# Kernel tuning notes

Hardware: AMD Instinct MI355X
Metric: run time of the kernel (lower is better)

The kernel has to match this reference:

```python
"""Bidirectional hybrid encoder block: Griffin-style gated parallel merge of an HGRN2 bidirectional gated linear recurrence and a QK-normalised GQA with 2-D axial rotary positions, between a macaron pair of half-step SwiGLU FFNs. 16 learned meta tokens are prepended before the first layer and dropped at the end.

Inputs: x (BATCH, SEQ, D_MODEL) float32 plus the learned parameters built in setup_inputs().
Output: (BATCH, SEQ, D_MODEL).
"""
import jax, jax.numpy as jnp
from jax import lax

D_MODEL = 1024
BATCH = 1
SEQ = 16384
DEPTH = 1

N_META = 16
GRID_W = 64
CHUNK = 128
Q_BLOCK = 128
EPS = 1e-6
HG_HEADS = 4
HG_K = 128
HG_V = 128
HG_KW = HG_HEADS * HG_K
HG_VW = HG_HEADS * HG_V
AT_HEADS = 8
AT_KV_HEADS = 2
AT_HD = 64
AT_GROUP = AT_HEADS // AT_KV_HEADS
AT_W = AT_HEADS * AT_HD
AT_KVW = AT_KV_HEADS * AT_HD
ROPE_THETA = 10000.0
ROPE_AXIS = AT_HD // 2
D_FF = 2816
IN_SIZES = (HG_KW, HG_VW, HG_KW, HG_KW, HG_VW, AT_W, AT_KVW, AT_KVW, D_MODEL, D_MODEL)
D_IN = sum(IN_SIZES)


def rms_norm(x, w):
    xf = x.astype(jnp.float32)
    y = xf * lax.rsqrt(jnp.mean(xf * xf, axis=-1, keepdims=True) + EPS)
    return (y * w.astype(jnp.float32)).astype(x.dtype)


def swiglu(x, w_gate, w_up, w_down):
    return (jax.nn.silu(x @ w_gate) * (x @ w_up)) @ w_down


def split_cols(z, sizes):
    outs = []
    start = 0
    for s in sizes:
        outs.append(z[..., start:start + s])
        start += s
    return outs


def axial_rope_tables(n_real):
    rows = n_real // GRID_W
    row = jnp.repeat(jnp.arange(rows, dtype=jnp.float32), GRID_W)
    col = jnp.tile(jnp.arange(GRID_W, dtype=jnp.float32), rows)
    zeros = jnp.zeros((N_META,), jnp.float32)
    row = jnp.concatenate([zeros, row])
    col = jnp.concatenate([zeros, col])
    inv = ROPE_THETA ** (-jnp.arange(0, ROPE_AXIS, 2, dtype=jnp.float32) / ROPE_AXIS)
    ang = jnp.concatenate([row[:, None] * inv, col[:, None] * inv], axis=-1)
    return jnp.cos(ang), jnp.sin(ang)


def apply_rope(x, cos, sin):
    xf = x.astype(jnp.float32).reshape(x.shape[:-1] + (AT_HD // 2, 2))
    x1, x2 = xf[..., 0], xf[..., 1]
    c = cos[None, :, None, :]
    s = sin[None, :, None, :]
    out = jnp.stack([x1 * c - x2 * s, x1 * s + x2 * c], axis=-1).reshape(x.shape)
    return out.astype(x.dtype)


def attend(qb, k, v):
    s = jnp.einsum('bkgqd,bksd->bkgqs', qb, k, preferred_element_type=jnp.float32) * (AT_HD ** -0.5)
    p = jax.nn.softmax(s, axis=-1)
    return jnp.einsum('bkgqs,bksd->bkgqd', p.astype(v.dtype), v)


def axial_gqa(zq, zk, zv, q_norm_w, k_norm_w, cos, sin):
    B, L, _ = zq.shape
    q = rms_norm(zq.reshape(B, L, AT_HEADS, AT_HD), q_norm_w)
    k = rms_norm(zk.reshape(B, L, AT_KV_HEADS, AT_HD), k_norm_w)
    v = zv.reshape(B, L, AT_KV_HEADS, AT_HD)
    q = apply_rope(q, cos, sin)
    k = apply_rope(k, cos, sin)
    q = q.transpose(0, 2, 1, 3).reshape(B, AT_KV_HEADS, AT_GROUP, L, AT_HD)
    k = k.transpose(0, 2, 1, 3)
    v = v.transpose(0, 2, 1, 3)
    n_real = L - N_META
    n_blk = n_real // Q_BLOCK
    o_meta = attend(q[:, :, :, :N_META], k, v)
    q_real = jnp.moveaxis(q[:, :, :, N_META:].reshape(B, AT_KV_HEADS, AT_GROUP, n_blk, Q_BLOCK, AT_HD), 3, 0)
    o_real = lax.map(lambda qb: attend(qb, k, v), q_real)
    o_real = jnp.moveaxis(o_real, 0, 3).reshape(B, AT_KV_HEADS, AT_GROUP, n_real, AT_HD)
    o = jnp.concatenate([o_meta, o_real], axis=3)
    return o.transpose(0, 3, 1, 2, 4).reshape(B, L, AT_W)


def gla_chunked(q, k, v, logf):
    B, T, H, K = q.shape
    n = T // CHUNK
    def to_chunks(a):
        return a.reshape(B, n, CHUNK, H, a.shape[-1]).transpose(1, 0, 3, 2, 4)
    mask = jnp.tril(jnp.ones((CHUNK, CHUNK), dtype=bool))

    def step(S, xs):
        qc, kc, vc, lc = xs
        b = jnp.cumsum(lc, axis=2)
        o_inter = jnp.einsum('bhck,bhkv->bhcv', qc * jnp.exp(b), S)
        diff = jnp.where(mask[None, None, :, :, None], b[:, :, :, None, :] - b[:, :, None, :, :], -jnp.inf)
        attn = jnp.einsum('bhtk,bhsk,bhtsk->bhts', qc, kc, jnp.exp(diff))
        o_intra = jnp.einsum('bhts,bhsv->bhtv', attn, vc)
        b_last = b[:, :, -1:, :]
        S_new = jnp.exp(b_last[:, :, 0, :])[..., None] * S + jnp.einsum('bhsk,bhsv->bhkv', kc * jnp.exp(b_last - b), vc)
        return S_new, o_inter + o_intra

    S0 = jnp.zeros((B, H, K, v.shape[-1]), jnp.float32)
    _, o = lax.scan(step, S0, (to_chunks(q), to_chunks(k), to_chunks(v), to_chunks(logf)))
    return o.transpose(1, 0, 3, 2, 4).reshape(B, T, H, v.shape[-1])


def hgrn2_bidir(zq, zi, zf_f, zf_b, zg, lb_f, lb_b, out_norm_w):
    B, L, _ = zq.shape
    q = jax.nn.silu(zq.astype(jnp.float32)).reshape(B, L, HG_HEADS, HG_K)
    v = zi.astype(jnp.float32).reshape(B, L, HG_HEADS, HG_V)

    def gates(zf, lb):
        lb = lb.reshape(HG_HEADS, HG_K)
        kk = (1.0 - lb) * jax.nn.sigmoid(-zf.astype(jnp.float32).reshape(B, L, HG_HEADS, HG_K))
        return kk, jnp.log1p(-kk)

    k_f, lf_f = gates(zf_f, lb_f)
    k_b, lf_b = gates(zf_b, lb_b)
    n_pad = CHUNK - N_META
    pad = lambda a: jnp.pad(a, ((0, 0), (n_pad, 0), (0, 0), (0, 0)))
    flip = lambda a: jnp.flip(a, axis=1)
    q_p, v_p = pad(q), pad(v)
    o_fwd = gla_chunked(q_p, pad(k_f), v_p, pad(lf_f))
    o_bwd = flip(gla_chunked(flip(q_p), flip(pad(k_b)), flip(v_p), flip(pad(lf_b))))
    o = (o_fwd + o_bwd)[:, n_pad:]
    o = o * lax.rsqrt(jnp.mean(o * o, axis=-1, keepdims=True) + EPS) * out_norm_w.astype(jnp.float32).reshape(HG_HEADS, HG_V)
    o = o.reshape(B, L, HG_VW) * jax.nn.silu(zg.astype(jnp.float32))
    return o.astype(zq.dtype)


def setup_inputs(seed: int = 0) -> dict:
    key = jax.random.key(seed)
    ks = jax.random.split(key, 24)
    nrm = lambda k, shape, fan_in: jax.random.normal(k, shape, jnp.float32) * (fan_in ** -0.5)
    gain = lambda k, shape: 1.0 + 0.01 * jax.random.normal(k, shape, jnp.float32)
    return {
        'x': jax.random.normal(ks[0], (BATCH, SEQ, D_MODEL), jnp.float32),
        'meta_tokens': jax.random.normal(ks[1], (N_META, D_MODEL), jnp.float32),
        'ffn1_norm': gain(ks[2], (DEPTH, D_MODEL)),
        'ffn1_w_gate': nrm(ks[3], (DEPTH, D_MODEL, D_FF), D_MODEL),
        'ffn1_w_up': nrm(ks[4], (DEPTH, D_MODEL, D_FF), D_MODEL),
        'ffn1_w_down': nrm(ks[5], (DEPTH, D_FF, D_MODEL), D_FF),
        'mix_norm': gain(ks[6], (DEPTH, D_MODEL)),
        'w_in': nrm(ks[7], (DEPTH, D_MODEL, D_IN), D_MODEL),
        'hg_lb_fwd': 0.1 * jax.random.normal(ks[8], (DEPTH + 1, HG_KW), jnp.float32),
        'hg_lb_bwd': 0.1 * jax.random.normal(ks[9], (DEPTH + 1, HG_KW), jnp.float32),
        'hg_out_norm': gain(ks[10], (DEPTH, HG_VW)),
        'q_norm': gain(ks[11], (DEPTH, AT_HD)),
        'k_norm': gain(ks[12], (DEPTH, AT_HD)),
        'w_up_a': nrm(ks[13], (DEPTH, HG_VW, D_MODEL), HG_VW),
        'w_up_b': nrm(ks[14], (DEPTH, AT_W, D_MODEL), AT_W),
        'w_out': nrm(ks[15], (DEPTH, D_MODEL, D_MODEL), D_MODEL),
        'ffn2_norm': gain(ks[16], (DEPTH, D_MODEL)),
        'ffn2_w_gate': nrm(ks[17], (DEPTH, D_MODEL, D_FF), D_MODEL),
        'ffn2_w_up': nrm(ks[18], (DEPTH, D_MODEL, D_FF), D_MODEL),
        'ffn2_w_down': nrm(ks[19], (DEPTH, D_FF, D_MODEL), D_FF),
    }


def reference(x, meta_tokens, ffn1_norm, ffn1_w_gate, ffn1_w_up, ffn1_w_down, mix_norm, w_in, hg_lb_fwd, hg_lb_bwd, hg_out_norm, q_norm, k_norm, w_up_a, w_up_b, w_out, ffn2_norm, ffn2_w_gate, ffn2_w_up, ffn2_w_down):
    B, n_real, _ = x.shape
    meta = jnp.broadcast_to(meta_tokens.astype(x.dtype)[None], (B, N_META, D_MODEL))
    h = jnp.concatenate([meta, x], axis=1)
    cos, sin = axial_rope_tables(n_real)
    lb_fwd_all = jnp.cumsum(jax.nn.softmax(hg_lb_fwd.astype(jnp.float32), axis=0), axis=0)
    lb_bwd_all = jnp.cumsum(jax.nn.softmax(hg_lb_bwd.astype(jnp.float32), axis=0), axis=0)
    for layer in range(DEPTH):
        h = h + 0.5 * swiglu(rms_norm(h, ffn1_norm[layer]), ffn1_w_gate[layer], ffn1_w_up[layer], ffn1_w_down[layer])
        u = rms_norm(h, mix_norm[layer])
        z = u @ w_in[layer]
        zq_a, zi_a, zf_f, zf_b, zg_a, zq_b, zk_b, zv_b, zgate_a, zgate_b = split_cols(z, IN_SIZES)
        y_a = hgrn2_bidir(zq_a, zi_a, zf_f, zf_b, zg_a, lb_fwd_all[layer], lb_bwd_all[layer], hg_out_norm[layer])
        y_b = axial_gqa(zq_b, zk_b, zv_b, q_norm[layer], k_norm[layer], cos, sin)
        mixed = jax.nn.sigmoid(zgate_a) * (y_a @ w_up_a[layer]) + jax.nn.sigmoid(zgate_b) * (y_b @ w_up_b[layer])
        h = h + mixed @ w_out[layer]
        h = h + 0.5 * swiglu(rms_norm(h, ffn2_norm[layer]), ffn2_w_gate[layer], ffn2_w_up[layer], ffn2_w_down[layer])
    return h[:, N_META:]
```

## Files before the change

### kernel.hip

```cpp
#include <hip/hip_runtime.h>
#include <cstdio>
#include <cstdint>
#include <cmath>
namespace pg8 {
#define PG8_LAS __attribute__((address_space(3)))
typedef unsigned short bf16_t;
typedef short bf16x8 __attribute__((ext_vector_type(8)));
typedef float f32x4 __attribute__((ext_vector_type(4)));
typedef unsigned u32x4 __attribute__((ext_vector_type(4)));
constexpr int BM = 256, BK = 64, HALF = 128, HTB = HALF * BK * 2  , STAGE_BYTES = 8 * HTB, NXCD = 8, WGM = 8;

__host__ __device__ __forceinline__ int lds_byte(int r, int c) { const int st = (r >> 4) * 2 + (c >> 5), rr = r & 15, cc = c & 31, ob = rr * 64 + cc * 2; return st * 1024 + (ob ^ (((ob >> 9) & 1) << 5)); }
__host__ __device__ __forceinline__ void stage_rc(int b, int& R, int& C) { const int st = b / 1024, sb = b % 1024, swz = sb ^ (((sb >> 9) & 1) << 5); R = (st >> 1) * 16 + swz / 64; C = (st & 1) * 32 + (swz % 64) / 2; }
__host__ __device__ __forceinline__ int perm32(int rho) { const int n = rho >> 4, i = rho & 15; return 8 * (i >> 2) + 4 * n + (i & 3); }

struct Unit { int pm, pn, idx; };
struct Gemm { const bf16_t* A; const bf16_t* Bt; int M, N, K; };

struct StaticOrder {
    int nM, nN, nwg, G, c;
    __host__ __device__ void init(int M, int N, int G_, int c_) { nM = M / BM; nN = N / BM; nwg = nM * nN; G = G_; c = c_; }
    __host__ __device__ bool next(int i, Unit& u) const {
        const long L = (long)i * G + c; if (L >= nwg) return false;
        int wgid = (int)L; { const int q = nwg / NXCD, r = nwg % NXCD, xcd = wgid % NXCD, off = wgid / NXCD; wgid = (xcd < r ? xcd * (q + 1) : r * (q + 1) + (xcd - r) * q) + off; }
// ... 1064 lines not shown
    LDS_WAIT(); asm volatile("" ::: "memory");
    const int c = lane & 7;
#pragma unroll
    for (int j = 0; j < 4; ++j) { const int n = (lane >> 3) + 8 * j; const LAS float* s = scr + (8 * c) * 33 + n;
        v4u o; o.x = pk2(s[0 * 33], s[1 * 33]); o.y = pk2(s[2 * 33], s[3 * 33]); o.z = pk2(s[4 * 33], s[5 * 33]); o.w = pk2(s[6 * 33], s[7 * 33]);
        const int nn = n0 + n; const int drow = (KIND == 0) ? row_off + nn : ((KIND == 1) ? 256 * (nn >> 7) + (nn & 127) + row_off : win_rowmap(nn));
        *(GAS v4u*)(WT + (size_t)drow * K + k0 + 8 * c) = o; }
    LDS_WAIT(); asm volatile("" ::: "memory");
}
__device__ __forceinline__ void row_to_bf16(int lane, const float* xrow, bf16* orow, float* ssq16) {
    const GAS f32x4* xr = (const GAS f32x4*)xrow + lane;
    f32x4 v[4]; float s = 0.f;
#pragma unroll
    for (int j = 0; j < 4; ++j) { v[j] = xr[64 * j]; s += (v[j].x * v[j].x + v[j].y * v[j].y) + (v[j].z * v[j].z + v[j].w * v[j].w); }
    s = wave_sum(s);
    GAS unsigned long long* o8 = (GAS unsigned long long*)orow + lane;
#pragma unroll
    for (int j = 0; j < 4; ++j) o8[64 * j] = (unsigned long long)pk2(v[j].x, v[j].y) | ((unsigned long long)pk2(v[j].z, v[j].w) << 32);
    if (lane < 16) ssq16[lane] = (lane == 0) ? s : 0.f;
}
__device__ __forceinline__ void sincos_d(double a, float& sn, float& cs) {
    const double TWO_PI = 6.283185307179586476925286766559;
    const double k = __builtin_rint(a / TWO_PI); const double x = a - k * TWO_PI;
    const double x2 = x * x; double ts = 1.0, tc = 1.0, ss = 1.0, cc = 1.0;
#pragma unroll
    for (int i = 1; i <= 13; ++i) { tc = -tc * x2 / (double)((2 * i - 1) * (2 * i)); ts = -ts * x2 / (double)((2 * i) * (2 * i + 1)); cc += tc; ss += ts; }
    sn = (float)(ss * x); cs = (float)cc;
}
constexpr int I_G = (DM / 64) * (DFF / 32), I_D = (DFF / 64) * (DM / 32), I_IN = (DM / 64) * (NIN / 32), I_U = (HGW / 64) * (DM / 32), I_O = (DM / 64) * (DM / 32);
constexpr int CV_FFN1 = 2 * I_G + I_D, CV_IN = CV_FFN1 + I_IN, CV_ALL = CV_IN + 2 * I_U + I_O + 2 * I_G + I_D;
__device__ __forceinline__ void convert_items(Frame& F, int it_lo, int it_hi, int wrank, int nw) {
    LAS float* scr = (LAS float*)(F.lds + RING_OFF + F.wave * 16384);
    const int lane = (int)threadIdx.x & 63;
    bf16* Wb = WSP(bf16, WS_W);
    for (int it = it_lo + wrank; it < it_hi; it += nw) {
        int r = it;
        if (r < I_G) { p0_transpose_item<1>(F.in[3], DM, DFF, Wb + W_GU1 / 2, 0, F.in[2], scr, r, lane); continue; } r -= I_G;
        if (r < I_G) { p0_transpose_item<1>(F.in[4], DM, DFF, Wb + W_GU1 / 2, 128, F.in[2], scr, r, lane); continue; } r -= I_G;
        if (r < I_D) { p0_transpose_item<0>(F.in[5], DFF, DM, Wb + W_D1 / 2, 0, nullptr, scr, r, lane); continue; } r -= I_D;
        if (r < I_IN) { p0_transpose_item<2>(F.in[7], DM, NIN, Wb + W_IN / 2, 0, F.in[6], scr, r, lane); continue; } r -= I_IN;
        if (r < I_U) { p0_transpose_item<0>(F.in[13], HGW, DM, Wb + W_UP / 2, 0, nullptr, scr, r, lane); continue; } r -= I_U;
        if (r < I_U) { p0_transpose_item<0>(F.in[14], HGW, DM, Wb + W_UP / 2, 1024, nullptr, scr, r, lane); continue; } r -= I_U;
        if (r < I_O) { p0_transpose_item<0>(F.in[15], DM, DM, Wb + W_OUT / 2, 0, nullptr, scr, r, lane); continue; } r -= I_O;
        if (r < I_G) { p0_transpose_item<1>(F.in[17], DM, DFF, Wb + W_GU2 / 2, 0, F.in[16], scr, r, lane); continue; } r -= I_G;
        if (r < I_G) { p0_transpose_item<1>(F.in[18], DM, DFF, Wb + W_GU2 / 2, 128, F.in[16], scr, r, lane); continue; } r -= I_G;
        p0_transpose_item<0>(F.in[19], DFF, DM, Wb + W_D2 / 2, 0, nullptr, scr, r, lane);
    }
}
__device__ __forceinline__ void convert_in_idle_slot(Frame& F, int nwg, int it_lo, int it_hi) {
    const int cut = nwg % F.G, c = (int)blockIdx.x;
    if (c < cut) return;
    convert_items(F, it_lo, it_hi, (c - cut) * NWAVES + F.wave, (F.G - cut) * NWAVES);
    __syncthreads();
}
__device__ __forceinline__ void stagger_short_share(Frame& F, int nwg, int sleeps) {
    const int cut = nwg % F.G; if (cut == 0 || (int)blockIdx.x < cut) return;
    for (int i = 0; i < sleeps; ++i) __builtin_amdgcn_s_sleep(127);
}
__device__ __forceinline__ void p0_prologue(Frame& F) {
    const int gw = F.vcu * NWAVES + F.wave, NGW = F.G * NWAVES;
    convert_items(F, 0, CV_FFN1, gw, NGW);
    {
        const int lane = (int)threadIdx.x & 63;
        for (int m0 = gw; m0 < M; m0 += 4 * NGW) {
            f32x4 v[4][4]; float sq[4];
#pragma unroll
            for (int q = 0; q < 4; ++q) { const int m = m0 + q * NGW; const GAS f32x4* xr = (const GAS f32x4*)(F.in[0] + (size_t)(m < M ? m : m0) * DM) + lane;
#pragma unroll
                for (int j = 0; j < 4; ++j) v[q][j] = xr[64 * j]; }
#pragma unroll
            for (int q = 0; q < 4; ++q) { float t = 0.f;
#pragma unroll
                for (int j = 0; j < 4; ++j) t += (v[q][j].x * v[q][j].x + v[q][j].y * v[q][j].y) + (v[q][j].z * v[q][j].z + v[q][j].w * v[q][j].w);
                sq[q] = wave_sum(t); }
#pragma unroll
            for (int q = 0; q < 4; ++q) { const int m = m0 + q * NGW; if (m < M) {
                GAS unsigned long long* o8 = (GAS unsigned long long*)(WSP(bf16, WS_HB) + (size_t)m * DM) + lane;
#pragma unroll
                for (int j = 0; j < 4; ++j) o8[64 * j] = (unsigned long long)pk2(v[q][j].x, v[q][j].y) | ((unsigned long long)pk2(v[q][j].z, v[q][j].w) << 32);
                if (lane < 16) (WSP(float, WS_SSQ0) + (size_t)m * 16)[lane] = (lane == 0) ? sq[q] : 0.f; } }
        }
    }
    if (gw < NMETA) row_to_bf16(((int)threadIdx.x & 63), F.in[1] + (size_t)gw * DM, WSP(bf16, WS_MISC + MISC_METAB) + (size_t)gw * DM, WSP(float, WS_MISC + MISC_SSQ0M) + gw * 16);
}

__device__ __forceinline__ void misc_tables(Frame& F, int nwg) {
    const int cut = nwg % F.G; if ((int)blockIdx.x < cut) return;
#pragma unroll 1
    for (int gt = ((int)blockIdx.x - cut) * (NWAVES * 64) + (int)threadIdx.x; gt < 320 * 16 + 1024; gt += (F.G - cut) * (NWAVES * 64))
    if (gt < 320 * 16) {
        const int pos = gt >> 4, j = gt & 15;
        const double inv = (double)exp2f(-(float)j * (13.287712379549449f / 16.0f));
        float sn, cs; sincos_d((double)(pos < 256 ? pos : pos - 256) * inv, sn, cs);
        f32x2* tab = (pos < 256) ? WSP(f32x2, WS_MISC + MISC_ROPER) + pos * 16 + j : WSP(f32x2, WS_MISC + MISC_ROPEC) + (pos - 256) * 16 + j;
        *tab = (f32x2){cs, sn};
    } else {
        const int i = gt - 320 * 16, k = i & 511; const float* lb = (i < 512) ? F.in[8] : F.in[9];
        const float a0 = lb[k], a1 = lb[512 + k];
        (i < 512 ? WSP(float, WS_MISC + MISC_OMLF) : WSP(float, WS_MISC + MISC_OMLB))[k] = 1.0f / (1.0f + __expf(a0 - a1));
    }
}

template <int NG, int KS>
__device__ __forceinline__ void thin_job(const bf16* A, const bf16* Bt, const int (&brow)[NG], int K, LAS float* red, f32x4 (&acc)[NG], int wave, int lane) {
    const int kbeg = wave * KS * 32;
    const bf16* ap = A + (size_t)(lane & 15) * K + kbeg + 8 * (lane >> 4);
#pragma unroll
    for (int g = 0; g < NG; ++g) acc[g] = (f32x4){0.f, 0.f, 0.f, 0.f};
    bf16x8 af[KS];
#pragma unroll
    for (int s2 = 0; s2 < KS; ++s2) af[s2] = *(const GAS bf16x8*)(ap + 32 * s2);
#pragma unroll
    for (int g = 0; g < NG; ++g) {
        const bf16* bp = Bt + (size_t)(brow[g] + (lane & 15)) * K + kbeg + 8 * (lane >> 4);
        bf16x8 bfr[KS];
#pragma unroll
        for (int s2 = 0; s2 < KS; ++s2) bfr[s2] = *(const GAS bf16x8*)(bp + 32 * s2);
#pragma unroll
        for (int s2 = 0; s2 < KS; ++s2) acc[g] = __builtin_amdgcn_mfma_f32_16x16x32_bf16(af[s2], bfr[s2], acc[g], 0, 0, 0);
    }
#pragma unroll
    for (int g = 0; g < NG; ++g) *(LAS f32x4*)(red + ((wave * NG + g) * 64 + lane) * 4) = acc[g];
    __syncthreads();
    if (wave == 0) {
#pragma unroll
        for (int g = 0; g < NG; ++g) { f32x4 sum = acc[g];
#pragma unroll
            for (int w2 = 1; w2 < 8; ++w2) sum += *(const LAS f32x4*)(red + ((w2 * NG + g) * 64 + lane) * 4);
            acc[g] = sum; }
    }
    __syncthreads();
}
__device__ __forceinline__ int slack_first(int nwg, int G, int njobs) { const int cut = nwg % G; return (cut && G - cut >= njobs) ? cut : 0; }
__device__ __forceinline__ void meta_p1(Frame& F) {
    const int job = (int)blockIdx.x - slack_first((M / 256) * (NGU / 256), F.G, DFF / 32); if (job < 0 || job >= DFF / 32) return;
    const int j0 = 32 * job, j1 = j0 + 16, lane = (int)threadIdx.x & 63;
    const int brow[4] = {256 * (j0 >> 7) + (j0 & 127), 256 * (j0 >> 7) + (j0 & 127) + 128, 256 * (j1 >> 7) + (j1 & 127), 256 * (j1 >> 7) + (j1 & 127) + 128};
    f32x4 acc[4];
    thin_job<4, 4>(WSP(bf16, WS_MISC + MISC_METAB), WSP(bf16, WS_W + W_GU1), brow, DM, (LAS float*)(F.lds + RING_OFF), acc, F.wave, lane);
    if (F.wave != 0) return;
    const float* ssq = WSP(float, WS_MISC + MISC_SSQ0M); bf16* act = WSP(bf16, WS_MISC + MISC_ACTM);
#pragma unroll
    for (int r = 0; r < 4; ++r) { const int row = 4 * (lane >> 4) + r; const float rs = rsqrtf(ssq[row * 16] * (1.0f / 1024.0f) + pg8::RMS_EPS);
        act[(size_t)row * DFF + j0 + (lane & 15)] = (bf16)f2bf(pg8::fast_silu(acc[0][r] * rs) * (acc[1][r] * rs));
        act[(size_t)row * DFF + j1 + (lane & 15)] = (bf16)f2bf(pg8::fast_silu(acc[2][r] * rs) * (acc[3][r] * rs)); }
}
__device__ __forceinline__ void meta_p2(Frame& F) {
    const int job = (int)blockIdx.x; if (job >= DM / 16) return;
    const int c0 = 16 * job, lane = (int)threadIdx.x & 63;
    const int brow[1] = {c0};
    f32x4 acc[1];
    thin_job<1, 11>(WSP(bf16, WS_MISC + MISC_ACTM), WSP(bf16, WS_W + W_D1), brow, DFF, (LAS float*)(F.lds + RING_OFF), acc, F.wave, lane);
    if (F.wave != 0) return;
    float* h1 = WSP(float, WS_MISC + MISC_H1M); bf16* h1b = WSP(bf16, WS_MISC + MISC_H1MB); float* ssqm = WSP(float, WS_MISC + MISC_SSQM);
#pragma unroll
    for (int r = 0; r < 4; ++r) { const int row = 4 * (lane >> 4) + r; const size_t o = (size_t)row * DM + c0 + (lane & 15);
        const float v = F.in[1][o] + 0.5f * acc[0][r]; h1[o] = v; h1b[o] = (bf16)f2bf(v);
        float sq = v * v; sq += __shfl_xor(sq, 1); sq += __shfl_xor(sq, 2); sq += __shfl_xor(sq, 4); sq += __shfl_xor(sq, 8);
        if ((lane & 15) == 0) ssqm[row * 64 + job] = sq; }
}
__device__ __forceinline__ void meta_p3(Frame& F) {
    const int lane = (int)threadIdx.x & 63;
    bf16* HV = WSP(bf16, WS_Z + Z_HV); bf16* ZFF = WSP(bf16, WS_Z + Z_ZFF); bf16* KB = WSP(bf16, WS_Z + Z_KB); bf16* VB = WSP(bf16, WS_Z + Z_VB);
    if ((int)blockIdx.x == F.G - 1) {
        const v4u zero = {0u, 0u, 0u, 0u};
        for (int p = (int)threadIdx.x; p < 112 * 512 / 8; p += NWAVES * 64) { ((GAS v4u*)HV)[p] = zero; ((GAS v4u*)ZFF)[p] = zero; }
        for (int p = (int)threadIdx.x; p < 112 * 128 / 8; p += NWAVES * 64) { ((GAS v4u*)(KB + (size_t)(M + 16) * 128))[p] = zero; ((GAS v4u*)(VB + (size_t)(M + 16) * 128))[p] = zero; }
    }
    const int job = (int)blockIdx.x - slack_first((M / 256) * (NIN / 256), F.G, 20); if (job < 0 || job >= 20) return;
    int brow[4];
    if (job < 16) {
#pragma unroll
        for (int g = 0; g < 4; ++g) brow[g] = (job < 8 ? 512 : 1024) + 64 * (job & 7) + 16 * g;
    } else {
#pragma unroll
        for (int g = 0; g < 4; ++g) brow[g] = 3072 + 128 * (g >> 1) + 32 * (job - 16) + 16 * (g & 1);
    }
    f32x4 x[4];
    thin_job<4, 4>(WSP(bf16, WS_MISC + MISC_H1MB), WSP(bf16, WS_W + W_IN), brow, DM, (LAS float*)(F.lds + RING_OFF), x, F.wave, lane);
// ... 13 lines not shown
#pragma unroll
            for (int g = 0; g < 4; ++g) { float v = x[g][r] * rs4[r];
                if (job >= 8) v = __builtin_amdgcn_logf(1.0f - WSP(float, WS_MISC + MISC_OMLF)[64 * (job & 7) + 16 * g + (lane & 15)] * __builtin_amdgcn_rcpf(1.0f + __builtin_amdgcn_exp2f(v * 1.4426950408889634f)));
                dst[(size_t)(112 + row) * HGW + 16 * g + (lane & 15)] = (bf16)f2bf(v); } }
    } else {
        const int hh = job - 16;
#pragma unroll
        for (int r = 0; r < 4; ++r) {
            const int row = 4 * (lane >> 4) + r; float v[4]; float ss = 0.f;
#pragma unroll
            for (int g = 0; g < 4; ++g) { v[g] = x[g][r] * rs4[r]; ss += v[g] * v[g]; }
            if (hh < 2) { ss += __shfl_xor(ss, 1); ss += __shfl_xor(ss, 2); ss += __shfl_xor(ss, 4); ss += __shfl_xor(ss, 8);
                const float rn = rsqrtf(ss * (1.0f / 64.0f) + pg8::RMS_EPS);
#pragma unroll
                for (int g = 0; g < 4; ++g) v[g] *= rn * F.in[12][16 * g + (lane & 15)]; }
            bf16* dst = (hh < 2 ? KB : VB) + (size_t)(M + row) * 128 + 64 * (hh & 1);
#pragma unroll
            for (int g = 0; g < 4; ++g) dst[16 * g + (lane & 15)] = (bf16)f2bf(v[g]);
        }
    }
}

typedef LAS const char* lds_cptr;
typedef short v4i16_t __attribute__((ext_vector_type(4)));
__device__ __forceinline__ s16x4 vtr(lds_cptr p) { return __builtin_bit_cast(s16x4, __builtin_amdgcn_ds_read_tr16_b64_v4i16((LAS v4i16_t*)p)); }
__device__ __forceinline__ int crow(int r, int hi) { return (r & 3) + 8 * (r >> 2) + 4 * hi; }
__device__ __forceinline__ int hg_img_off(int tb, int k, int seg) { return tb * 8192 + (k ^ ((k >> 4) & 1)) * 64 + ((seg ^ (k >> 2)) & 3) * 16; }
__device__ __forceinline__ bf16x8 trfrag(lds_cptr img, int tb, int ks, int lane) {
    const int k0 = 16 * ks + 8 * (lane >> 5) + ((lane & 15) >> 2), seg = ((lane >> 4) & 1) * 2 + ((lane & 3) >> 1), sub = (lane & 1) * 8;
    const s16x4 lo = vtr(img + hg_img_off(tb, k0, seg) + sub), hi = vtr(img + hg_img_off(tb, k0 + 4, seg) + sub);
    return (bf16x8){lo[0], lo[1], lo[2], lo[3], hi[0], hi[1], hi[2], hi[3]};
}
__device__ __forceinline__ bf16* hg_slot(Frame& F, int dir, int j, int h) { return (bf16*)F.out + ((size_t)((dir * 128 + (j - 1)) * 4 + h) << 14); }

typedef unsigned u32x2g __attribute__((ext_vector_type(2)));
__device__ __forceinline__ void hg_load8(const bf16* base  , int sg, int cq, u32x2g (&r)[8]) {
    const bf16* p = base + (size_t)(8 * sg) * HGW + 4 * cq;
#pragma unroll
    for (int i = 0; i < 8; ++i) r[i] = *(const GAS u32x2g*)(p + (size_t)i * HGW);
}
__device__ __forceinline__ float hg_elem(const u32x2g (&r)[8], int i, int c) { const unsigned w = (c < 2) ? r[i].x : r[i].y; return (c & 1) ? __uint_as_float(w & 0xffff0000u) : __uint_as_float(w << 16); }
__device__ __forceinline__ unsigned hg_raw(const u32x2g (&r)[8], int i, int c) { const unsigned w = (c < 2) ? r[i].x : r[i].y; return (c & 1) ? (w >> 16) : (w & 0xffffu); }
__device__ __forceinline__ f32x4 hg_gates8(const u32x2g (&z)[8], float (&kk)[4][8], LAS float* tot, int sg, int cq) {
    f32x4 run = {0.f, 0.f, 0.f, 0.f};
#pragma unroll
    for (int c = 0; c < 4; ++c)
#pragma unroll
        for (int i = 0; i < 8; ++i) { const float g = hg_elem(z, i, c); run[c] += g; kk[c][i] = 1.0f - __builtin_amdgcn_exp2f(g); }
    *(LAS f32x4*)(tot + sg * 128 + 4 * cq) = run;
    return run;
}
__device__ __forceinline__ void hg_prefix(const LAS float* tot, const f32x4 own, int sg, int cq, int dir, f32x4& pre, f32x4& ref, f32x4& all) {
    f32x4 lo = {0.f, 0.f, 0.f, 0.f}, hi = lo, pf = lo;
#pragma unroll
    for (int s2 = 0; s2 < 16; ++s2) { const f32x4 v = *(const LAS f32x4*)(tot + s2 * 128 + 4 * cq); const float m = (s2 < sg) ? 1.0f : 0.0f;
        if (s2 < 8) lo += v; else hi += v;
        pf[0] = __builtin_fmaf(v[0], m, pf[0]); pf[1] = __builtin_fmaf(v[1], m, pf[1]); pf[2] = __builtin_fmaf(v[2], m, pf[2]); pf[3] = __builtin_fmaf(v[3], m, pf[3]); }
    all = lo + hi;
    if (dir) { pre = all - pf - own; ref = hi; } else { pre = pf; ref = lo; }
}
__device__ __forceinline__ v4u hg_pack8(const float (&x)[8], int dir) {
    v4u w;
    if (!dir) { w.x = pk2(x[0], x[1]); w.y = pk2(x[2], x[3]); w.z = pk2(x[4], x[5]); w.w = pk2(x[6], x[7]); }
    else { w.x = pk2(x[7], x[6]); w.y = pk2(x[5], x[4]); w.z = pk2(x[3], x[2]); w.w = pk2(x[1], x[0]); }
    return w;
}
__device__ __forceinline__ v4u hg_pack8raw(const u32x2g (&r)[8], int c, int dir) {
    v4u w;
    if (!dir) { w.x = hg_raw(r, 0, c) | (hg_raw(r, 1, c) << 16); w.y = hg_raw(r, 2, c) | (hg_raw(r, 3, c) << 16); w.z = hg_raw(r, 4, c) | (hg_raw(r, 5, c) << 16); w.w = hg_raw(r, 6, c) | (hg_raw(r, 7, c) << 16); }
    else { w.x = hg_raw(r, 7, c) | (hg_raw(r, 6, c) << 16); w.y = hg_raw(r, 5, c) | (hg_raw(r, 4, c) << 16); w.z = hg_raw(r, 3, c) | (hg_raw(r, 2, c) << 16); w.w = hg_raw(r, 1, c) | (hg_raw(r, 0, c) << 16); }
    return w;
}
template <int DIR> __device__ __forceinline__ void hg_pass2_state(const float (&kk)[8], const u32x2g (&zr)[8], int cc, float pre, float B, float (&kx)[8]) {
    float b = pre;
#pragma unroll
    for (int ii = 0; ii < 8; ++ii) { constexpr int dummy = 0; (void)dummy; const int i = DIR ? 7 - ii : ii; const float k = kk[i]; b += hg_elem(zr, i, cc); kx[i] = k * __builtin_amdgcn_exp2f(B - b); }
}
template <int DIR> __device__ __forceinline__ void hg_pass2_out(const float (&kk)[8], const u32x2g (&zr)[8], const u32x2g (&qr)[8], int cc, float pre, float rref, float (&qx)[8], float (&kx)[8]) {
    float b = pre;
#pragma unroll
    for (int ii = 0; ii < 8; ++ii) { const int i = DIR ? 7 - ii : ii; const float k = kk[i]; b += hg_elem(zr, i, cc); const float e = b - rref;
        qx[i] = hg_elem(qr, i, cc) * __builtin_amdgcn_exp2f(fminf(e, 115.f)); kx[i] = k * __builtin_amdgcn_exp2f(fminf(-e, 115.f)); }
}
#define HG4_DECODE(uid_, c_, h_, d_) const int d_ = ((uid_) >= 512) ? 1 : 0, c_ = d_ ? 2 + (((uid_) - 512) >> 2) : ((uid_) >> 2), h_ = (uid_) & 3
#define HG4_ISSUE_LOADS(uid_) do { HG4_DECODE(uid_, cN_, hN_, dN_); const size_t cb_ = ((size_t)128 * cN_) * HGW + hN_ * 128; \
        hg_load8(WSP(bf16, WS_Z + (dN_ ? Z_ZFB : Z_ZFF)) + cb_, sg, cq, zr); hg_load8(WSP(bf16, WS_Z + Z_HV) + cb_, sg, cq, vr); } while (0)
__device__ __forceinline__ void hg_state_phase(Frame& F) {
    const int w = F.wave;
    LAS float* tot = (LAS float*)(F.lds + HL_TOT);
    if (F.vcu >= 1020) return;
    u32x2g zr[8], vr[8];
    { const int tid = threadIdx.x, cq = tid & 31, sg = tid >> 5; HG4_ISSUE_LOADS(F.vcu); }
#pragma unroll 1
    for (int uid = F.vcu; uid < 1020; uid += F.G) {
        int tid_ = threadIdx.x; asm volatile("" : "+v"(tid_));
        const int tid = tid_, lane = tid & 63, r = lane & 31, hi = lane >> 5, cq = tid & 31, sg = tid >> 5;
        HG4_DECODE(uid, c, h, dir);
        const int sgu = dir ? 15 - sg : sg;
        float kk[4][8];
        const f32x4 own = hg_gates8(zr, kk, tot, sg, cq);
#pragma unroll
        for (int cc = 0; cc < 4; ++cc) *(LAS v4u*)(F.lds + HL_VT + (4 * cq + cc) * HL_PITCH + sgu * 16) = hg_pack8raw(vr, cc, dir);
        __syncthreads();
        f32x4 pre, ref, B; hg_prefix(tot, own, sg, cq, dir, pre, ref, B);
#pragma unroll
        for (int cc = 0; cc < 4; ++cc) {
            float kx[8];
            if (dir) hg_pass2_state<1>(kk[cc], zr, cc, pre[cc], B[cc], kx); else hg_pass2_state<0>(kk[cc], zr, cc, pre[cc], B[cc], kx);
            *(LAS v4u*)(F.lds + HL_QH + (4 * cq + cc) * HL_PITCH + sgu * 16) = hg_pack8(kx, dir);
        }
        if (sg == 0) { f32x4 dd; dd[0] = __builtin_amdgcn_exp2f(B[0]); dd[1] = __builtin_amdgcn_exp2f(B[1]); dd[2] = __builtin_amdgcn_exp2f(B[2]); dd[3] = __builtin_amdgcn_exp2f(B[3]); *(f32x4*)(WSP(float, WS_MISC + (dir ? MISC_DB : MISC_DF)) + c * HGW + h * 128 + 4 * cq) = dd; }
        if (uid + F.G < 1020) HG4_ISSUE_LOADS(uid + F.G);
        __syncthreads();
        const int vb = w >> 1;
#pragma unroll
        for (int kbi = 0; kbi < 2; ++kbi) {
            const int kb = 2 * (w & 1) + kbi; f32x16 acc = {};
#pragma unroll
            for (int ks = 0; ks < 8; ++ks) {
                const bf16x8 a = *(const LAS bf16x8*)(F.lds + HL_VT + (32 * vb + r) * HL_PITCH + (16 * ks + 8 * hi) * 2);
                const bf16x8 bq = *(const LAS bf16x8*)(F.lds + HL_QH + (32 * kb + r) * HL_PITCH + (16 * ks + 8 * hi) * 2);
                acc = __builtin_amdgcn_mfma_f32_32x32x16_bf16(bq, a, acc, 0, 0, 0);
            }
            LAS unsigned char* ut = F.lds + HL_ST + (32 * vb + r) * HL_PITCH + (32 * kb + 4 * hi) * 2;
#pragma unroll
            for (int q4 = 0; q4 < 4; ++q4) { u32x2g w; w.x = pk2(acc[4 * q4], acc[4 * q4 + 1]); w.y = pk2(acc[4 * q4 + 2], acc[4 * q4 + 3]); *(LAS u32x2g*)(ut + 16 * q4) = w; }
        }
        __syncthreads();
        { bf16* slot = hg_slot(F, dir, dir ? c - 1 : c + 1, h);
#pragma unroll
          for (int j = 0; j < 4; ++j) { const int p = tid + 512 * j, v = p >> 4, k8 = (p & 15) * 8; *(GAS v4u*)(slot + (size_t)v * 128 + k8) = *(const LAS v4u*)(F.lds + HL_ST + v * HL_PITCH + k8 * 2); } }
    }
    __syncthreads();
}
#undef HG4_ISSUE_LOADS
#undef HG4_DECODE
__device__ __forceinline__ void hg_scan_phase(Frame& F) {
    if ((int)threadIdx.x >= 256) return;
    for (int task = F.vcu * 256 + (int)threadIdx.x; task < 65536; task += F.G * 256) {
        const int dir = task >> 15, h = (task >> 13) & 3, p = task & 8191, v = p >> 6, k = (p & 63) * 2;
        const float* dd = WSP(float, WS_MISC + (dir ? MISC_DB : MISC_DF)) + h * 128 + k;
        unsigned* base = (unsigned*)(hg_slot(F, dir, 1, h) + v * 128 + k);
        const size_t jstride = (size_t)4 * 8192;
        const int j0 = dir ? 127 : 1, step = dir ? -1 : 1;
        unsigned w0 = base[(size_t)(j0 - 1) * jstride]; float s0 = pg8::bf_lo(w0), s1 = pg8::bf_hi(w0);
#pragma unroll 1
        for (int n = 0; n < 127 - dir; n += 32) {
            unsigned wv[32]; f32x2 dv[32];
#pragma unroll
            for (int q = 0; q < 32; ++q) { const int j = j0 + step * (n + q + 1); const bool ok = (n + q) < 127 - dir; const int jj = ok ? j : j0;
                wv[q] = base[(size_t)(jj - 1) * jstride]; dv[q] = *(const f32x2*)(dd + (size_t)(jj - step) * HGW); }
#pragma unroll
            for (int q = 0; q < 32; ++q) { if ((n + q) < 127 - dir) { const int j = j0 + step * (n + q + 1);
                s0 = dv[q].x * s0 + pg8::bf_lo(wv[q]); s1 = dv[q].y * s1 + pg8::bf_hi(wv[q]);
                base[(size_t)(j - 1) * jstride] = pk2(s0, s1); } }
        }
    }
}
template <int CTRL> __device__ __forceinline__ float dpp_add(float v) { return v + __builtin_bit_cast(float, __builtin_amdgcn_update_dpp(0, __builtin_bit_cast(int, v), CTRL, 0xf, 0xf, false)); }
#define HG_ISSUE_LOADS(cN, hN, dirN) do { \
        const size_t cb_ = ((size_t)128 * (cN)) * HGW + (hN) * 128; \
        hg_load8(WSP(bf16, WS_Z + ((dirN) ? Z_ZFB : Z_ZFF)) + cb_, sg, cq, zr); \
        const bool hs_ = !((dirN) == 1 && (cN) == 128); const bf16* sl_ = hg_slot(F, (dirN), hs_ ? (cN) : 1, (hN)); \
        _Pragma("unroll") for (int j_ = 0; j_ < 4; ++j_) { const int p_ = tid + 512 * j_; sraw[j_] = *(const GAS v4u*)(sl_ + (size_t)(p_ >> 4) * 128 + (p_ & 15) * 8); } } while (0)
__device__ __forceinline__ void hg_out_phase(Frame& F, bf16* yabase) {
    const int w = F.wave, vh = w >> 2, tb = vh ? 3 - (w & 3) : (w & 3);
    LAS float* tot = (LAS float*)(F.lds + HL_TOT); LAS float* er = (LAS float*)(F.lds + HL_ER); LAS float* ssqx = (LAS float*)(F.lds + HL_SSQ); LAS float* ox = (LAS float*)(F.lds);
    const lds_cptr QH = (lds_cptr)(F.lds + HL_QH), KH = (lds_cptr)(F.lds + HL_KH);
    const int nun = (512 - F.vcu + F.G - 1) / F.G;
    if (nun <= 0) return;
    u32x2g zr[8]; v4u sraw[4];
    { const int tid = threadIdx.x, cq = tid & 31, sg = tid >> 5; HG_ISSUE_LOADS(1 + (F.vcu >> 2), F.vcu & 3, 0); }
    f32x16 of0 = {}, of1 = {};
#pragma unroll 1
    for (int st = 0; st < 2 * nun; ++st) {
        int tid_ = threadIdx.x; asm volatile("" : "+v"(tid_));
        const int tid = tid_, lane = tid & 63, r = lane & 31, hi = lane >> 5, cq = tid & 31, sg = tid >> 5;
        const int uid = F.vcu + (st >> 1) * F.G, c = 1 + (uid >> 2), h = uid & 3, dir = st & 1;
        const bool hasS = !(dir == 1 && c == 128);
        const int sgu = dir ? 15 - sg : sg;
        u32x2g qr[8], vr[8];
        { const size_t cb = ((size_t)128 * c) * HGW + h * 128; hg_load8(WSP(bf16, WS_Z + Z_HQ) + cb, sg, cq, qr); hg_load8(WSP(bf16, WS_Z + Z_HV) + cb, sg, cq, vr); }
        float kk[4][8];
        const f32x4 own = hg_gates8(zr, kk, tot, sg, cq);
#pragma unroll
        for (int cc = 0; cc < 4; ++cc) *(LAS v4u*)(F.lds + HL_VT + (4 * cq + cc) * HL_PITCH + sgu * 16) = hg_pack8raw(vr, cc, dir);
        __syncthreads();
        f32x4 pre, rref, ball; hg_prefix(tot, own, sg, cq, dir, pre, rref, ball);
#pragma unroll
        for (int cc = 0; cc < 4; ++cc) {
            float qx[8], kx[8];
            if (dir) hg_pass2_out<1>(kk[cc], zr, qr, cc, pre[cc], rref[cc], qx, kx); else hg_pass2_out<0>(kk[cc], zr, qr, cc, pre[cc], rref[cc], qx, kx);
            const int off = hg_img_off(sgu >> 2, 4 * cq + cc, sgu & 3);
            *(LAS v4u*)(F.lds + HL_QH + off) = hg_pack8(qx, dir); *(LAS v4u*)(F.lds + HL_KH + off) = hg_pack8(kx, dir);
        }
// ... 50 lines not shown
        else {
            int lane2 = lane; asm volatile("" : "+v"(lane2)); const int r2 = lane2 & 31, hi2 = lane2 >> 5;
            int ub = (32 * tb + 4 * hi2) * OX_PITCH + 64 * vh + r2; asm volatile("" : "+v"(ub));
#pragma unroll
            for (int g = 0; g < 16; ++g) { const int cg = ((g & 3) + 8 * (g >> 2)) * OX_PITCH; ox[ub + cg] = o0[g]; ox[ub + cg + 32] = o1[g]; }
            int tid2 = tid; asm volatile("" : "+v"(tid2));
            v4u hgr[4];
            { const bf16* hgp = WSP(bf16, WS_Z + Z_HG) + ((size_t)128 * c + (tid2 >> 2)) * HGW + h * 128 + 32 * (tid2 & 3);
#pragma unroll
              for (int j = 0; j < 4; ++j) hgr[j] = *(const GAS v4u*)(hgp + 8 * j); }
            const float* ow = F.in[10] + h * 128 + 64 * vh + r2; const float w0 = ow[0], w1 = ow[32];
            __syncthreads();
            int tbase = 32 * tb + 4 * hi2; asm volatile("" : "+v"(tbase));
            { const int rb = (127 - tbase) * OX_PITCH + 64 * vh + r2;
              float sqv[16];
#pragma unroll
              for (int g = 0; g < 16; ++g) { const int cg = (g & 3) + 8 * (g >> 2);
                of0[g] += ox[rb - cg * OX_PITCH]; of1[g] += ox[rb - cg * OX_PITCH + 32];
                sqv[g] = of0[g] * of0[g] + of1[g] * of1[g]; }
#pragma unroll
              for (int g = 0; g < 16; ++g) { float sq = sqv[g]; sq = dpp_add<0xB1>(sq); sq = dpp_add<0x4E>(sq); sq = dpp_add<0x141>(sq); sq = dpp_add<0x140>(sq); sqv[g] = sq; }
              if ((r2 & 15) == 0) {
#pragma unroll
                for (int g = 0; g < 16; ++g) { const int cg = (g & 3) + 8 * (g >> 2); ssqx[(tbase + cg) * 4 + 2 * vh + (r2 >> 4)] = sqv[g]; } } }
            __syncthreads();
            { const int yb = tbase * OX_PITCH + 64 * vh + r2;
#pragma unroll
              for (int g = 0; g < 16; ++g) { const int cg = (g & 3) + 8 * (g >> 2);
                const f32x4 pp = *(const LAS f32x4*)(ssqx + (tbase + cg) * 4);
                const float rn = rsqrtf(((pp[0] + pp[1]) + (pp[2] + pp[3])) * (1.0f / 128.0f) + pg8::RMS_EPS);
                ox[yb + cg * OX_PITCH] = of0[g] * rn * w0; ox[yb + cg * OX_PITCH + 32] = of1[g] * rn * w1; } }
            __syncthreads();
            { const int t = tid2 >> 2, c0 = 32 * (tid2 & 3);
              bf16* ya = yabase + ((size_t)128 * c + t) * HGW + h * 128 + c0;
#pragma unroll
              for (int j = 0; j < 4; ++j) { const f32x4 y0 = *(const LAS f32x4*)(ox + t * OX_PITCH + c0 + 8 * j), y1 = *(const LAS f32x4*)(ox + t * OX_PITCH + c0 + 8 * j + 4); const v4u gq = hgr[j]; v4u o;
                  o.x = pk2(y0[0] * pg8::bf_lo(gq.x), y0[1] * pg8::bf_hi(gq.x)); o.y = pk2(y0[2] * pg8::bf_lo(gq.y), y0[3] * pg8::bf_hi(gq.y));
                  o.z = pk2(y1[0] * pg8::bf_lo(gq.z), y1[1] * pg8::bf_hi(gq.z)); o.w = pk2(y1[2] * pg8::bf_lo(gq.w), y1[3] * pg8::bf_hi(gq.w));
                  *(GAS v4u*)(ya + 8 * j) = o; } }
            __syncthreads();
        }
    }
}
#undef HG_ISSUE_LOADS

struct Args { const float* in[20]; float* out; unsigned char* ws; int ph_lo, ph_hi; };
__global__ void __launch_bounds__(NWAVES * 64, 2) mk_fwd(Args args) {
    extern __shared__ __attribute__((aligned(16))) unsigned char lds[];
    Frame F;
    F.lds = (LAS unsigned char*)lds;
    F.MISC = (volatile LAS unsigned*)(F.lds + MISC_OFF);
    F.wave = __builtin_amdgcn_readfirstlane((int)threadIdx.x >> 6);
    F.G = gridDim.x; { const int bx = blockIdx.x; F.vcu = (F.G % 8 == 0) ? (bx % 8) * (F.G / 8) + bx / 8 : bx; }
    F.ws = args.ws; F.out = args.out;
#pragma unroll
    for (int i = 0; i < 20; ++i) F.in[i] = args.in[i];
    F.ctl = (gu32*)(F.ws + WS_CTL);
    for (int u = (int)threadIdx.x; u < (LDS_BYTES - LDSCTL_OFF) / 4; u += NWAVES * 64) ((LAS unsigned*)(F.lds + LDSCTL_OFF))[u] = 0u;
    __syncthreads();
    XcdBarrier bar; bar.bar = (unsigned*)(F.ctl + CW_BAR); bar.x = 0; bar.st = nullptr;
    if (N_LAUNCHES == 1) bar = xcd_barrier_post((unsigned*)(F.ctl + CW_BAR), F.MISC + 8);
    const int lo = args.ph_lo, hi = args.ph_hi;
    bf16* Wb = WSP(bf16, WS_W); bf16* HB = WSP(bf16, WS_HB); bf16* ACT = WSP(bf16, WS_Z); bf16* MIXED = WSP(bf16, WS_Z + Z_HV);

#ifndef PHMASK
#define PHMASK 0x7ff
#endif
#define IN(k) (((PHMASK >> (k)) & 1) && lo <= (k) && (k) < hi)
#define SEAM(k) do { if ((k) + 1 < hi) xcd_barrier(bar); } while (0)
#define PH_GATEUP(W_off, SSQ_off) do { \
        pg8::Gemm g{HB, Wb + (W_off) / 2, M, NGU, DM}; pg8::RsOrder S; S.init(M, NGU, F.G, (int)blockIdx.x); S.ssqp = WSP(float, SSQ_off); S.tab = (LAS float*)(F.lds + RS_OFF); S.prefill(); \
        pg8::EpiSwiglu E{ACT, (const LAS float*)(F.lds + RS_OFF), DFF}; \
        pg8::gemm_phase<pg8::EpiSwiglu, pg8::RsOrder, true, true>(F.lds + RING_OFF, g, S, E); } while (0)
#define PH_RES(Aptr, W_off, Kdim, BASE32, BASE16, OUT32, HBOUT, SSQOUT, SCALE) do { \
        pg8::Gemm g{Aptr, Wb + (W_off) / 2, M, DM, Kdim}; pg8::StaticOrder S; S.init(M, DM, F.G, (int)blockIdx.x); \
        if (S.nwg <= F.G) { pg8::EpiResT E{BASE16, OUT32, HBOUT, SSQOUT, SCALE}; pg8::gemm_phase<pg8::EpiResT, pg8::StaticOrder, true, true>(F.lds + RING_OFF, g, S, E); }     \
        else { pg8::EpiRes E{BASE32, BASE16, OUT32, HBOUT, SSQOUT, SCALE}; pg8::gemm_phase<pg8::EpiRes, pg8::StaticOrder, true, true>(F.lds + RING_OFF, g, S, E); } } while (0)

#ifndef DUP_PHASE
#define DUP_PHASE -1
#endif
#define DUP(k) (DUP_PHASE == (k))
    if (IN(0)) { if (DUP(0)) { p0_prologue(F); xcd_barrier(bar); } p0_prologue(F); SEAM(0); }
    if (IN(1)) { if (DUP(1)) { meta_p1(F); PH_GATEUP(W_GU1, WS_SSQ0); xcd_barrier(bar); } meta_p1(F); misc_tables(F, (M / 256) * (NGU / 256)); convert_in_idle_slot(F, (M / 256) * (NGU / 256), CV_FFN1, CV_IN); PH_GATEUP(W_GU1, WS_SSQ0); SEAM(1); }
    if (IN(2)) { if (DUP(2)) { meta_p2(F); PH_RES(ACT, W_D1, DFF, (const float*)nullptr, HB, (float*)nullptr, HB, WSP(float, WS_SSQ1), 0.5f); xcd_barrier(bar); } meta_p2(F); PH_RES(ACT, W_D1, DFF, (const float*)nullptr, HB, (float*)nullptr, HB, WSP(float, WS_SSQ1), 0.5f); SEAM(2); }
#define PH_MIX() do { \
        meta_p3(F); \
        pg8::Gemm g{HB, Wb + W_IN / 2, M, NIN, DM}; pg8::RsOrder S; S.init(M, NIN, F.G, (int)blockIdx.x); S.ssqp = WSP(float, WS_SSQ1); S.tab = (LAS float*)(F.lds + RS_OFF); S.prefill(); \
        pg8::EpiMix E{(const LAS float*)(F.lds + RS_OFF), WSP(bf16, WS_Z + Z_HQ) + 128 * HGW, WSP(bf16, WS_Z + Z_HV) + 128 * HGW, WSP(bf16, WS_Z + Z_ZFF) + 128 * HGW, WSP(bf16, WS_Z + Z_ZFB) + 128 * HGW, WSP(bf16, WS_Z + Z_HG) + 128 * HGW, \
                      WSP(bf16, WS_Z + Z_QO), WSP(bf16, WS_Z + Z_KB), WSP(bf16, WS_Z + Z_VB), WSP(bf16, WS_Z + Z_GA), WSP(bf16, WS_Z + Z_GB), \
                      F.in[11], F.in[12], WSP(pg8::f32x2, WS_MISC + MISC_ROPER), WSP(pg8::f32x2, WS_MISC + MISC_ROPEC), attn_body::C2, WSP(float, WS_MISC + MISC_OMLF), WSP(float, WS_MISC + MISC_OMLB)}; \
        pg8::gemm_phase<pg8::EpiMix, pg8::RsOrder, true, true>(F.lds + RING_OFF, g, S, E); } while (0)
    if (IN(3)) { if (DUP(3)) { PH_MIX(); xcd_barrier(bar); } convert_in_idle_slot(F, (M / 256) * (NIN / 256), CV_IN, CV_ALL); PH_MIX(); SEAM(3); }
    if (IN(4)) { if (DUP(4)) { hg_state_phase(F); xcd_barrier(bar); } hg_state_phase(F); SEAM(4); }
    if (IN(5)) {
        if (DUP(5)) { const attn_body::AttnTensors ATd{WSP(bf16, WS_Z + Z_QO), WSP(bf16, WS_Z + Z_KB), WSP(bf16, WS_Z + Z_VB), Wb, F.in[11], F.in[12]}; attn_body::attn_phase<8>((char*)lds + RING_OFF, ATd, F.vcu, F.G); xcd_barrier(bar); }
        hg_scan_phase(F);
        const attn_body::AttnTensors AT{WSP(bf16, WS_Z + Z_QO), WSP(bf16, WS_Z + Z_KB), WSP(bf16, WS_Z + Z_VB), WSP(bf16, WS_Z + Z_QO), F.in[11], F.in[12]};
        attn_body::attn_phase<8>((char*)lds + RING_OFF, AT, F.vcu, F.G);
        SEAM(5);
    }
    if (IN(6)) { if (DUP(6)) { hg_out_phase(F, Wb); xcd_barrier(bar); } hg_out_phase(F, WSP(bf16, WS_Z + Z_HQ)); SEAM(6); }
    for (int rep7 = 0; rep7 < (DUP(7) ? 2 : 1); ++rep7)
    if (IN(7)) {
        if (rep7) xcd_barrier(bar);
        pg8::Gemm g{WSP(bf16, WS_Z + Z_HQ) + 128 * HGW, Wb + W_UP / 2, 2 * M, 2 * DM, HGW}; pg8::UpOrder S; S.init(F.G, (int)blockIdx.x);
        pg8::EpiUp E{WSP(bf16, WS_Z + Z_GA), WSP(bf16, WS_Z + Z_GB), MIXED};
        pg8::gemm_phase<pg8::EpiUp, pg8::UpOrder, true, true>(F.lds + RING_OFF, g, S, E);
        SEAM(7);
    }
    if (IN(8)) { PH_RES(MIXED, W_OUT, DM, (const float*)nullptr, HB, (float*)nullptr, HB, WSP(float, WS_SSQ2), 1.0f); SEAM(8); }
    if (IN(9)) { if (DUP(9)) { PH_GATEUP(W_GU2, WS_SSQ2); xcd_barrier(bar); } stagger_short_share(F, (M / 256) * (NGU / 256), 3); PH_GATEUP(W_GU2, WS_SSQ2); SEAM(9); }
    if (IN(10)) { PH_RES(ACT, W_D2, DFF, (const float*)nullptr, HB, F.out, (bf16*)nullptr, (float*)nullptr, 0.5f);
    }
#undef IN
#undef SEAM
}

extern "C" void kernel_launch(void* const* d_in, const int* in_sizes, int n_in, void* d_out, int out_size, void* d_ws, size_t ws_size, hipStream_t stream) {
    static int grid = 0;
    if (grid == 0) {
        if (n_in != 20 || in_sizes[0] != M * DM || out_size != M * DM || ws_size < WS_END) { fprintf(stderr, "kernel_launch: built for 20 inputs, x/out of %d floats, >= %zu bytes of workspace; got n_in %d, in0 %d, out %d, ws %zu; nothing launched\n", M * DM, (size_t)WS_END, n_in, n_in > 0 ? in_sizes[0] : -1, out_size, ws_size); grid = -1; return; }
        int dev = 0, cus = 0, per_cu = 0;
        if (hipGetDevice(&dev) != hipSuccess || hipDeviceGetAttribute(&cus, hipDeviceAttributeMultiprocessorCount, dev) != hipSuccess) { fprintf(stderr, "kernel_launch: device query failed\n"); grid = -1; return; }
        if (hipFuncSetAttribute((const void*)mk_fwd, hipFuncAttributeMaxDynamicSharedMemorySize, LDS_BYTES) != hipSuccess) { fprintf(stderr, "kernel_launch: hipFuncSetAttribute failed\n"); grid = -1; return; }
        if (hipOccupancyMaxActiveBlocksPerMultiprocessor(&per_cu, (const void*)mk_fwd, NWAVES * 64, LDS_BYTES) != hipSuccess || per_cu < 1) { fprintf(stderr, "kernel_launch: occupancy query reports %d workgroups per CU\n", per_cu); per_cu = 1; }
        (void)hipGetLastError();
        if (cus < DFF / 16) { fprintf(stderr, "kernel_launch: %d CUs; the meta-token side path deals one job per workgroup and needs >= %d workgroups; nothing launched\n", cus, DFF / 16); grid = -1; return; }
        grid = cus;
    }
    if (grid < 0) return;
    if (hipMemsetAsync((char*)d_ws + WS_CTL, 0, CTL_ZERO_BYTES, stream) != hipSuccess) { fprintf(stderr, "kernel_launch: memset failed\n"); return; }
    Args a{};
    for (int i = 0; i < 20; ++i) a.in[i] = (const float*)d_in[i];
    a.out = (float*)d_out; a.ws = (unsigned char*)d_ws;
    for (int li = 0; li < N_LAUNCHES; ++li) {
        a.ph_lo = (N_LAUNCHES == 1) ? 0 : li; a.ph_hi = (N_LAUNCHES == 1) ? N_PHASES : li + 1;
        hipLaunchKernelGGL(mk_fwd, dim3(grid), dim3(NWAVES * 64), LDS_BYTES, stream, a);
        const hipError_t le = hipPeekAtLastError();
        if (le != hipSuccess) { fprintf(stderr, "kernel_launch: launch %d failed: %s\n", li, hipGetErrorName(le)); break; }
    }
}
```

Before: 1.378 ms.

## Pair forward/backward HGRN2 state chunks to reuse V tiles; fold rope tables into prologue

The HGRN2 state phase now groups work into blocks of four steps per workgroup, interleaving forward and backward directions for the same chunk and head. The V tile is loaded and written to LDS only once per pair, and both directions use the same unflipped layout. The rope/gate table setup moves out of the phase-1 idle slot into the prologue, indexed by workgroup id. This cuts redundant V global loads and LDS stores, but it changes the backward-direction layout and scheduling granularity, which can cause correctness or load-balance issues.

```diff
diff --git a/kernel.hip b/kernel.hip
--- a/kernel.hip
+++ b/kernel.hip
@@ -1170,19 +1170,14 @@
         }
     }
     if (gw < NMETA) row_to_bf16(((int)threadIdx.x & 63), F.in[1] + (size_t)gw * DM, WSP(bf16, WS_MISC + MISC_METAB) + (size_t)gw * DM, WSP(float, WS_MISC + MISC_SSQ0M) + gw * 16);
-}
-
-__device__ __forceinline__ void misc_tables(Frame& F, int nwg) {
-    const int cut = nwg % F.G; if ((int)blockIdx.x < cut) return;
-#pragma unroll 1
-    for (int gt = ((int)blockIdx.x - cut) * (NWAVES * 64) + (int)threadIdx.x; gt < 320 * 16 + 1024; gt += (F.G - cut) * (NWAVES * 64))
+    const int gt = F.vcu * (NWAVES * 64) + (int)threadIdx.x;
     if (gt < 320 * 16) {
         const int pos = gt >> 4, j = gt & 15;
         const double inv = (double)exp2f(-(float)j * (13.287712379549449f / 16.0f));
         float sn, cs; sincos_d((double)(pos < 256 ? pos : pos - 256) * inv, sn, cs);
         f32x2* tab = (pos < 256) ? WSP(f32x2, WS_MISC + MISC_ROPER) + pos * 16 + j : WSP(f32x2, WS_MISC + MISC_ROPEC) + (pos - 256) * 16 + j;
         *tab = (f32x2){cs, sn};
-    } else {
+    } else if (gt < 320 * 16 + 1024) {
         const int i = gt - 320 * 16, k = i & 511; const float* lb = (i < 512) ? F.in[8] : F.in[9];
         const float a0 = lb[k], a1 = lb[512 + k];
         (i < 512 ? WSP(float, WS_MISC + MISC_OMLF) : WSP(float, WS_MISC + MISC_OMLB))[k] = 1.0f / (1.0f + __expf(a0 - a1));
@@ -1362,35 +1357,42 @@
     for (int ii = 0; ii < 8; ++ii) { const int i = DIR ? 7 - ii : ii; const float k = kk[i]; b += hg_elem(zr, i, cc); const float e = b - rref;
         qx[i] = hg_elem(qr, i, cc) * __builtin_amdgcn_exp2f(fminf(e, 115.f)); kx[i] = k * __builtin_amdgcn_exp2f(fminf(-e, 115.f)); }
 }
-#define HG4_DECODE(uid_, c_, h_, d_) const int d_ = ((uid_) >= 512) ? 1 : 0, c_ = d_ ? 2 + (((uid_) - 512) >> 2) : ((uid_) >> 2), h_ = (uid_) & 3
-#define HG4_ISSUE_LOADS(uid_) do { HG4_DECODE(uid_, cN_, hN_, dN_); const size_t cb_ = ((size_t)128 * cN_) * HGW + hN_ * 128; \
-        hg_load8(WSP(bf16, WS_Z + (dN_ ? Z_ZFB : Z_ZFF)) + cb_, sg, cq, zr); hg_load8(WSP(bf16, WS_Z + Z_HV) + cb_, sg, cq, vr); } while (0)
+#define HG4_DECODE(s_, c_, h_, d_, nv_) int c_, h_, d_; bool nv_; \
+        if ((s_) < 8) { c_ = (s_) >> 2; h_ = (s_) & 3; d_ = 0; nv_ = true; } \
+        else if ((s_) < 1016) { const int q_ = (s_) - 8; c_ = 2 + (q_ >> 3); h_ = (q_ >> 1) & 3; d_ = q_ & 1; nv_ = (d_ == 0); } \
+        else { c_ = 128; h_ = (s_) - 1016; d_ = 1; nv_ = true; }
+#define HG4_ISSUE_LOADS(s_) do { HG4_DECODE(s_, cN_, hN_, dN_, nvN_); const size_t cb_ = ((size_t)128 * cN_) * HGW + hN_ * 128; \
+        hg_load8(WSP(bf16, WS_Z + (dN_ ? Z_ZFB : Z_ZFF)) + cb_, sg, cq, zr); if (nvN_) hg_load8(WSP(bf16, WS_Z + Z_HV) + cb_, sg, cq, vr); } while (0)
 __device__ __forceinline__ void hg_state_phase(Frame& F) {
     const int w = F.wave;
     LAS float* tot = (LAS float*)(F.lds + HL_TOT);
-    if (F.vcu >= 1020) return;
+    if (F.vcu >= 255) return;
     u32x2g zr[8], vr[8];
-    { const int tid = threadIdx.x, cq = tid & 31, sg = tid >> 5; HG4_ISSUE_LOADS(F.vcu); }
+    { const int tid = threadIdx.x, cq = tid & 31, sg = tid >> 5; HG4_ISSUE_LOADS(4 * F.vcu); }
 #pragma unroll 1
-    for (int uid = F.vcu; uid < 1020; uid += F.G) {
+    for (int blk = F.vcu; blk < 255; blk += F.G)
+#pragma unroll 1
+    for (int js = 0; js < 4; ++js) {
+        const int st = 4 * blk + js;
         int tid_ = threadIdx.x; asm volatile("" : "+v"(tid_));
         const int tid = tid_, lane = tid & 63, r = lane & 31, hi = lane >> 5, cq = tid & 31, sg = tid >> 5;
-        HG4_DECODE(uid, c, h, dir);
-        const int sgu = dir ? 15 - sg : sg;
+        HG4_DECODE(st, c, h, dir, newv);
         float kk[4][8];
         const f32x4 own = hg_gates8(zr, kk, tot, sg, cq);
-#pragma unroll
-        for (int cc = 0; cc < 4; ++cc) *(LAS v4u*)(F.lds + HL_VT + (4 * cq + cc) * HL_PITCH + sgu * 16) = hg_pack8raw(vr, cc, dir);
+        if (newv) {
+#pragma unroll
+            for (int cc = 0; cc < 4; ++cc) *(LAS v4u*)(F.lds + HL_VT + (4 * cq + cc) * HL_PITCH + sg * 16) = hg_pack8raw(vr, cc, 0);
+        }
         __syncthreads();
         f32x4 pre, ref, B; hg_prefix(tot, own, sg, cq, dir, pre, ref, B);
 #pragma unroll
         for (int cc = 0; cc < 4; ++cc) {
             float kx[8];
             if (dir) hg_pass2_state<1>(kk[cc], zr, cc, pre[cc], B[cc], kx); else hg_pass2_state<0>(kk[cc], zr, cc, pre[cc], B[cc], kx);
-            *(LAS v4u*)(F.lds + HL_QH + (4 * cq + cc) * HL_PITCH + sgu * 16) = hg_pack8(kx, dir);
+            *(LAS v4u*)(F.lds + HL_QH + (4 * cq + cc) * HL_PITCH + sg * 16) = hg_pack8(kx, 0);
         }
         if (sg == 0) { f32x4 dd; dd[0] = __builtin_amdgcn_exp2f(B[0]); dd[1] = __builtin_amdgcn_exp2f(B[1]); dd[2] = __builtin_amdgcn_exp2f(B[2]); dd[3] = __builtin_amdgcn_exp2f(B[3]); *(f32x4*)(WSP(float, WS_MISC + (dir ? MISC_DB : MISC_DF)) + c * HGW + h * 128 + 4 * cq) = dd; }
-        if (uid + F.G < 1020) HG4_ISSUE_LOADS(uid + F.G);
+        { const int sn = (js < 3) ? st + 1 : 4 * (blk + F.G); if (js < 3 || blk + F.G < 255) HG4_ISSUE_LOADS(sn); }
         __syncthreads();
         const int vb = w >> 1;
 #pragma unroll
@@ -1607,7 +1609,7 @@
 #endif
 #define DUP(k) (DUP_PHASE == (k))
     if (IN(0)) { if (DUP(0)) { p0_prologue(F); xcd_barrier(bar); } p0_prologue(F); SEAM(0); }
-    if (IN(1)) { if (DUP(1)) { meta_p1(F); PH_GATEUP(W_GU1, WS_SSQ0); xcd_barrier(bar); } meta_p1(F); misc_tables(F, (M / 256) * (NGU / 256)); convert_in_idle_slot(F, (M / 256) * (NGU / 256), CV_FFN1, CV_IN); PH_GATEUP(W_GU1, WS_SSQ0); SEAM(1); }
+    if (IN(1)) { if (DUP(1)) { meta_p1(F); PH_GATEUP(W_GU1, WS_SSQ0); xcd_barrier(bar); } meta_p1(F); convert_in_idle_slot(F, (M / 256) * (NGU / 256), CV_FFN1, CV_IN); PH_GATEUP(W_GU1, WS_SSQ0); SEAM(1); }
     if (IN(2)) { if (DUP(2)) { meta_p2(F); PH_RES(ACT, W_D1, DFF, (const float*)nullptr, HB, (float*)nullptr, HB, WSP(float, WS_SSQ1), 0.5f); xcd_barrier(bar); } meta_p2(F); PH_RES(ACT, W_D1, DFF, (const float*)nullptr, HB, (float*)nullptr, HB, WSP(float, WS_SSQ1), 0.5f); SEAM(2); }
 #define PH_MIX() do { \
         meta_p3(F); \
```

Measured after the change: 1.370 ms, median of 2. About the same (-0.5%).
